# Optimization experiments

Measured on AMD Instinct MI355X. Metric: run time of the kernel, lower is better.

## Reference

```python
import jax, jax.numpy as jnp
from jax import lax

D_MODEL = 2048
BATCH = 1
SEQ = 16384
DEPTH = 1

HEAD_DIM = 128
ROPE_THETA = 10000.0
Q_BLOCK = 128
LN_EPS = 1e-5
DEEPNORM_ALPHA = (2 * DEPTH) ** 0.25
DEEPNORM_BETA = (8 * DEPTH) ** -0.25
FFN_HIDDEN = 256 * ((8 * D_MODEL // 3 + 255) // 256)

NSA_HEADS = 8
NSA_KV_GROUPS = 2
NSA_HPG = NSA_HEADS // NSA_KV_GROUPS
CMP_BLOCK = 32
CMP_STRIDE = 16
CMP_HIDDEN = 2 * HEAD_DIM
SEL_BLOCK = 64
SEL_TOPK = 16
WIN = 512

DIL_PATTERNS = ((128, 1), (512, 4), (2048, 16))
N_DIL = len(DIL_PATTERNS)
DIL_HPG = 4
DIL_HEADS = N_DIL * DIL_HPG

NSA_Q_W = NSA_HEADS * HEAD_DIM
NSA_KV_W = NSA_KV_GROUPS * HEAD_DIM
NSA_GATE_W = NSA_HEADS * 3
DIL_W = DIL_HEADS * HEAD_DIM
IN_SIZES = (NSA_Q_W, NSA_KV_W, NSA_KV_W, NSA_KV_W, NSA_KV_W, NSA_KV_W, NSA_KV_W, NSA_GATE_W,
            DIL_W, DIL_W, DIL_W, D_MODEL, D_MODEL)
IN_WIDTH = sum(IN_SIZES)
BRANCH_A_W = NSA_HEADS * HEAD_DIM
BRANCH_B_W = DIL_HPG * HEAD_DIM


def _layer_norm(x, g, b):
    xf = x.astype(jnp.float32)
    mu = jnp.mean(xf, -1, keepdims=True)
    var = jnp.mean(jnp.square(xf - mu), -1, keepdims=True)
    y = (xf - mu) * lax.rsqrt(var + LN_EPS) * g.astype(jnp.float32) + b.astype(jnp.float32)
    return y.astype(x.dtype)


def _swiglu(x, w_gate, w_up, w_down):
    return (jax.nn.silu(x @ w_gate) * (x @ w_up)) @ w_down


def _rope(x):
    s = x.shape[-2]
    inv = ROPE_THETA ** (-jnp.arange(0, HEAD_DIM, 2, dtype=jnp.float32) / HEAD_DIM)
    ang = jnp.arange(s, dtype=jnp.float32)[:, None] * inv[None, :]
    cos, sin = jnp.cos(ang), jnp.sin(ang)
    x1, x2 = jnp.split(x.astype(jnp.float32), 2, axis=-1)
    return jnp.concatenate([x1 * cos - x2 * sin, x2 * cos + x1 * sin], -1).astype(x.dtype)


def _masked_softmax(s, mask):
    s = jnp.where(mask, s, -jnp.inf)
    m = jnp.max(s, -1, keepdims=True)
    m = jnp.where(jnp.isfinite(m), m, 0.0)
    e = jnp.exp(s - m)
    d = jnp.sum(e, -1, keepdims=True)
    return e / jnp.where(d > 0, d, 1.0)


def _compress(t, pos, w1, w2):
    s = t.shape[2]
    n_cmp = (s - CMP_BLOCK) // CMP_STRIDE + 1
    idx = jnp.arange(n_cmp)[:, None] * CMP_STRIDE + jnp.arange(CMP_BLOCK)[None, :]
    blk = t[:, :, idx] + pos.astype(t.dtype)
    blk = blk.reshape(blk.shape[:3] + (CMP_BLOCK * HEAD_DIM,))
    return jax.nn.gelu(blk @ w1) @ w2


def _nsa(q, k_cmp, v_cmp, k_slc, v_slc, k_win, v_win, gate_logits,
         ck_pos, ck_w1, ck_w2, cv_pos, cv_w1, cv_w2):
    b, _, s, _ = q.shape
    G, HPG, dh = NSA_KV_GROUPS, NSA_HPG, HEAD_DIM
    scale = dh ** -0.5
    q_plain = q.reshape(b, G, HPG, s, dh)
    q_rot = _rope(q).reshape(b, G, HPG, s, dh)
    kc = _compress(k_cmp, ck_pos, ck_w1, ck_w2)
    vc = _compress(v_cmp, cv_pos, cv_w1, cv_w2)
    n_cmp = kc.shape[2]
    n_sel = s // SEL_BLOCK
    top = min(SEL_TOPK, n_sel)
    cmp_end = jnp.arange(n_cmp) * CMP_STRIDE + CMP_BLOCK - 1
    c0 = jnp.arange(n_cmp) * CMP_STRIDE
    s0 = jnp.arange(n_sel) * SEL_BLOCK
    overlap = jnp.clip(jnp.minimum(c0[:, None] + CMP_BLOCK, s0[None, :] + SEL_BLOCK)
                       - jnp.maximum(c0[:, None], s0[None, :]), 0)
    cmp_to_sel = overlap.astype(jnp.float32) / CMP_STRIDE
    ks = _rope(k_slc).reshape(b, G, n_sel, SEL_BLOCK, dh)
    vs = v_slc.reshape(b, G, n_sel, SEL_BLOCK, dh)
    pad = ((0, 0), (0, 0), (WIN, 0), (0, 0))
    kw = jnp.pad(_rope(k_win), pad)
    vw = jnp.pad(v_win, pad)
    gates = jax.nn.sigmoid(gate_logits.astype(jnp.float32)).reshape(b, s, G, HPG, 3).transpose(0, 2, 3, 1, 4)
    bi = jnp.arange(b)[:, None, None, None]
    gi = jnp.arange(G)[None, :, None, None]
    blk_id = jnp.arange(n_sel)

    def block(i):
        start = i * Q_BLOCK
        t = start + jnp.arange(Q_BLOCK)
        qc = lax.dynamic_slice_in_dim(q_plain, start, Q_BLOCK, axis=3)
        qr = lax.dynamic_slice_in_dim(q_rot, start, Q_BLOCK, axis=3)
        sc = jnp.einsum('bghqd,bgnd->bghqn', qc, kc).astype(jnp.float32) * scale
        pc = _masked_softmax(sc, cmp_end[None, :] <= t[:, None])
        o_cmp = jnp.einsum('bghqn,bgnd->bghqd', pc.astype(vc.dtype), vc)
        imp = jnp.einsum('bghqn,nj->bgqj', pc, cmp_to_sel)
        cur = t // SEL_BLOCK
        valid = blk_id[None, :] <= cur[:, None]
        forced = (blk_id[None, :] == 0) | (blk_id[None, :] == cur[:, None]) | (blk_id[None, :] == cur[:, None] - 1)
        imp = jnp.where(valid, jnp.where(forced, jnp.inf, imp), -jnp.inf)
        _, top_idx = lax.top_k(imp, top)
        k_sel = ks[bi, gi, top_idx].reshape(b, G, Q_BLOCK, top * SEL_BLOCK, dh)
        v_sel = vs[bi, gi, top_idx].reshape(b, G, Q_BLOCK, top * SEL_BLOCK, dh)
        kpos = (top_idx[..., None] * SEL_BLOCK + jnp.arange(SEL_BLOCK)).reshape(b, G, Q_BLOCK, top * SEL_BLOCK)
        sel_mask = kpos <= t[:, None]
        ssl = jnp.einsum('bghqd,bgqkd->bghqk', qr, k_sel).astype(jnp.float32) * scale
        ps = _masked_softmax(ssl, sel_mask[:, :, None])
        o_slc = jnp.einsum('bghqk,bgqkd->bghqd', ps.astype(v_sel.dtype), v_sel)
        kwb = lax.dynamic_slice_in_dim(kw, start, Q_BLOCK + WIN, axis=2)
        vwb = lax.dynamic_slice_in_dim(vw, start, Q_BLOCK + WIN, axis=2)
        wpos = start - WIN + jnp.arange(Q_BLOCK + WIN)
        wmask = (wpos[None, :] >= 0) & (wpos[None, :] <= t[:, None]) & (wpos[None, :] > t[:, None] - WIN)
        sw = jnp.einsum('bghqd,bgkd->bghqk', qr, kwb).astype(jnp.float32) * scale
        pw = _masked_softmax(sw, wmask)
        o_win = jnp.einsum('bghqk,bgkd->bghqd', pw.astype(vwb.dtype), vwb)
        g = lax.dynamic_slice_in_dim(gates, start, Q_BLOCK, axis=3)
        o = g[..., 0:1] * o_cmp + g[..., 1:2] * o_slc + g[..., 2:3] * o_win
        return o.astype(q.dtype)

    out = lax.map(block, jnp.arange(s // Q_BLOCK))
    return out.transpose(1, 0, 4, 2, 3, 5).reshape(b, s, NSA_HEADS * dh)


def _dilated(q, k, v):
    b, _, s, dh = q.shape
    scale = dh ** -0.5
    qg = q.reshape(b, N_DIL, DIL_HPG, s, dh)
    kg = k.reshape(b, N_DIL, DIL_HPG, s, dh)
    vg = v.reshape(b, N_DIL, DIL_HPG, s, dh)

    def block(i):
        start = i * Q_BLOCK
        t = start + jnp.arange(Q_BLOCK)
        qb = lax.dynamic_slice_in_dim(qg, start, Q_BLOCK, axis=3)
        outs, lses = [], []
        for gidx, (win, dil) in enumerate(DIL_PATTERNS):
            n_keys = win // dil + 1
            kpos = t[:, None] - dil * jnp.arange(n_keys)[None, :]
            idx = jnp.maximum(kpos, 0)
            kk = kg[:, gidx][:, :, idx]
            vv = vg[:, gidx][:, :, idx]
            sc = jnp.einsum('bhqd,bhqkd->bhqk', qb[:, gidx], kk).astype(jnp.float32) * scale
            sc = jnp.where(kpos >= 0, sc, -jnp.inf)
            lse = jax.nn.logsumexp(sc, axis=-1)
            p = jnp.exp(sc - lse[..., None])
            outs.append(jnp.einsum('bhqk,bhqkd->bhqd', p.astype(vv.dtype), vv).astype(jnp.float32))
            lses.append(lse)
        w = jax.nn.softmax(jnp.stack(lses), axis=0)
        o = jnp.sum(w[..., None] * jnp.stack(outs), axis=0)
        return o.astype(q.dtype)

    out = lax.map(block, jnp.arange(s // Q_BLOCK))
    return out.transpose(1, 0, 3, 2, 4).reshape(b, s, DIL_HPG * dh)


def _mixer(h, w_in, ck_pos, ck_w1, ck_w2, cv_pos, cv_w1, cv_w2, w_branch_a, w_branch_b, w_o):
    b, s, _ = h.shape
    proj = h @ w_in
    points, acc = [], 0
    for size in IN_SIZES[:-1]:
        acc += size
        points.append(acc)
    (q_a, kc, vc, ksl, vsl, kwn, vwn, g_nsa, q_b, k_b, v_b, g_a, g_b) = jnp.split(proj, points, axis=-1)

    def heads(t, n):
        return t.reshape(b, s, n, HEAD_DIM).transpose(0, 2, 1, 3)

    y_a = _nsa(heads(q_a, NSA_HEADS), heads(kc, NSA_KV_GROUPS), heads(vc, NSA_KV_GROUPS),
               heads(ksl, NSA_KV_GROUPS), heads(vsl, NSA_KV_GROUPS), heads(kwn, NSA_KV_GROUPS),
               heads(vwn, NSA_KV_GROUPS), g_nsa, ck_pos, ck_w1, ck_w2, cv_pos, cv_w1, cv_w2) @ w_branch_a
    y_b = _dilated(_rope(heads(q_b, DIL_HEADS)), _rope(heads(k_b, DIL_HEADS)), heads(v_b, DIL_HEADS)) @ w_branch_b
    merged = jax.nn.sigmoid(g_a) * y_a + jax.nn.sigmoid(g_b) * y_b
    return merged @ w_o


def setup_inputs(seed: int = 0) -> dict:
    key = jax.random.key(seed)
    ks = jax.random.split(key, 26)
    L = DEPTH

    def nrm(k, shape, scale):
        return jax.random.normal(k, shape, jnp.float32) * scale

    def gain(k):
        return 1.0 + nrm(k, (L, D_MODEL), 0.02)

    return {
        "x": nrm(ks[0], (BATCH, SEQ, D_MODEL), 1.0),
        "ffn1_w_gate": nrm(ks[1], (L, D_MODEL, FFN_HIDDEN), D_MODEL ** -0.5),
        "ffn1_w_up": nrm(ks[2], (L, D_MODEL, FFN_HIDDEN), D_MODEL ** -0.5),
        "ffn1_w_down": nrm(ks[3], (L, FFN_HIDDEN, D_MODEL), DEEPNORM_BETA * FFN_HIDDEN ** -0.5),
        "ln_ffn1_g": gain(ks[4]),
        "ln_ffn1_b": nrm(ks[5], (L, D_MODEL), 0.02),
        "w_in": nrm(ks[6], (L, D_MODEL, IN_WIDTH), D_MODEL ** -0.5),
        "cmp_k_pos": nrm(ks[7], (L, CMP_BLOCK, HEAD_DIM), 0.1),
        "cmp_k_w1": nrm(ks[8], (L, CMP_BLOCK * HEAD_DIM, CMP_HIDDEN), (CMP_BLOCK * HEAD_DIM) ** -0.5),
        "cmp_k_w2": nrm(ks[9], (L, CMP_HIDDEN, HEAD_DIM), CMP_HIDDEN ** -0.5),
        "cmp_v_pos": nrm(ks[10], (L, CMP_BLOCK, HEAD_DIM), 0.1),
        "cmp_v_w1": nrm(ks[11], (L, CMP_BLOCK * HEAD_DIM, CMP_HIDDEN), (CMP_BLOCK * HEAD_DIM) ** -0.5),
        "cmp_v_w2": nrm(ks[12], (L, CMP_HIDDEN, HEAD_DIM), CMP_HIDDEN ** -0.5),
        "w_branch_a": nrm(ks[13], (L, BRANCH_A_W, D_MODEL), BRANCH_A_W ** -0.5),
        "w_branch_b": nrm(ks[14], (L, BRANCH_B_W, D_MODEL), BRANCH_B_W ** -0.5),
        "w_o": nrm(ks[15], (L, D_MODEL, D_MODEL), DEEPNORM_BETA * D_MODEL ** -0.5),
        "ln_mix_g": gain(ks[16]),
        "ln_mix_b": nrm(ks[17], (L, D_MODEL), 0.02),
        "ffn2_w_gate": nrm(ks[18], (L, D_MODEL, FFN_HIDDEN), D_MODEL ** -0.5),
        "ffn2_w_up": nrm(ks[19], (L, D_MODEL, FFN_HIDDEN), D_MODEL ** -0.5),
        "ffn2_w_down": nrm(ks[20], (L, FFN_HIDDEN, D_MODEL), DEEPNORM_BETA * FFN_HIDDEN ** -0.5),
        "ln_ffn2_g": gain(ks[21]),
        "ln_ffn2_b": nrm(ks[22], (L, D_MODEL), 0.02),
    }
# ... rest of the reference not shown
```

## Files before the change

kernel.hip:

```cpp
#include <hip/hip_runtime.h>
#include <hip/hip_cooperative_groups.h>
#include <cstdio>
#include <cstdint>
#include <cmath>
namespace cg = cooperative_groups;

#define LAS __attribute__((address_space(3)))
typedef unsigned short bf16_t;
typedef short bf16x8 __attribute__((ext_vector_type(8)));
typedef short s16x4 __attribute__((ext_vector_type(4)));
typedef float f32x4 __attribute__((ext_vector_type(4)));
typedef float f32x2 __attribute__((ext_vector_type(2)));
typedef unsigned u32x4 __attribute__((ext_vector_type(4)));
typedef unsigned u32x2 __attribute__((ext_vector_type(2)));

constexpr int S = 16384, DM = 2048, FF = 5632, NGU = 2 * FF, NWIN = 11520, WIN_SRC = 11288, PLD = 6144, NOLD = 1536;
constexpr float ALPHA = 1.189207115002721f;
constexpr float LN_EPS = 1e-5f;
constexpr float SL2 = 0.08838834764831845f * 1.4426950408889634f;
constexpr int PC_QA = 0, PC_KC = 1024, PC_VC = 1280, PC_QB = 1536, PC_KB = 3072, PC_VB = 4608;
constexpr size_t MiB = 1u << 20;
constexpr size_t WS_WAB = 1 * MiB, WS_WO = 13 * MiB, WS_CW1K = 21 * MiB, WS_CW1V = 23 * MiB, WS_CW2K = 25 * MiB, WS_CW2V = 25 * MiB + 65536, WS_CBIAS = 25 * MiB + 131072;
constexpr size_t WS_KC = 26 * MiB, WS_VC = 26 * MiB + 524288, WS_GN = 27 * MiB;
constexpr size_t WS_HF = 32 * MiB, WS_HB = 160 * MiB, WS_BIG = 224 * MiB;
constexpr size_t WS_GU = WS_BIG, WS_DN = WS_BIG + 44 * MiB, WS_ACT = WS_BIG + 66 * MiB;
constexpr size_t WS_PROJ = WS_BIG, WS_KSLF = WS_BIG + 192 * MiB, WS_VSLF = WS_BIG + 200 * MiB, WS_KWNF = WS_BIG + 208 * MiB, WS_VWNF = WS_BIG + 216 * MiB, WS_ROPE = WS_BIG + 224 * MiB;
constexpr size_t WS_WIN = 466 * MiB, WS_NSAOUT = 466 * MiB, WS_END = 514 * MiB;

constexpr int VROW = 288, VBUF_BYTES = 32 * VROW;
constexpr int IMP_LD = 260;
constexpr int OUT_OFF = VBUF_BYTES + 4 * IMP_LD * 4 + 256 + 512;
constexpr int WAVE_LDS = OUT_OFF + 4096;
constexpr int LDS_BYTES = 147456;
static_assert(8 * WAVE_LDS + 16 <= LDS_BYTES && 131072 <= LDS_BYTES, "LDS map");

typedef __bf16 bf16x2_t __attribute__((ext_vector_type(2)));
__device__ __forceinline__ unsigned cvt_pk_bf16(float lo, float hi) { f32x2 v = {lo, hi}; bf16x2_t b = __builtin_convertvector(v, bf16x2_t); return __builtin_bit_cast(unsigned, b); }
__device__ __forceinline__ float bf2f(unsigned short b) { return __uint_as_float(((unsigned)b) << 16); }
__device__ __forceinline__ float bflo(unsigned w) { return __uint_as_float(w << 16); }
__device__ __forceinline__ float bfhi(unsigned w) { return __uint_as_float(w & 0xffff0000u); }
// ... 143 lines not shown
    const float* res; float* out; float a, b;
    __device__ __forceinline__ void operator()(const pg8::Acc& acc, const pg8::Unit& u, int wr, int wc, int fr, int fq) const {
        const int row0 = u.pm * 256 + wr * 64 + fr, col0 = u.pn * 256 + wc * 32 + 4 * fq;
#pragma unroll
        for (int ai = 0; ai < 2; ++ai)
#pragma unroll
            for (int m = 0; m < 4; ++m) {
                const size_t off = (size_t)(row0 + ai * 128 + m * 16) * DM + col0;
#pragma unroll
                for (int bj = 0; bj < 2; ++bj)
#pragma unroll
                    for (int n = 0; n < 2; ++n) { const f32x4 r = *(const f32x4*)(res + off + bj * 128 + n * 16); *(f32x4*)(out + off + bj * 128 + n * 16) = r * a + acc[ai][bj][m][n] * b; }
            }
    }
};
struct EpiWin {
    static constexpr bool PERM = true;
    bf16_t* proj; bf16_t* sigg; bf16_t* gn; const float* cs; bf16_t* kslf;
    __device__ __forceinline__ void operator()(const pg8::Acc& acc, const pg8::Unit& u, int wr, int wc, int fr, int fq) const {
        const int tile = u.pn, row0 = u.pm * 256 + wr * 64 + fr, cw = wc * 32 + 8 * fq;
        if (tile < 28) {
            const bool rope = (tile == 6) | (tile == 8) | (tile >= 10 && tile < 22);
            const int dcol = (tile < 6 ? tile : tile - 4) * 256;
            if (!rope) {
                if (tile == 7 || tile == 9) {
                    unsigned char* VF = (unsigned char*)kslf + (tile == 7 ? (size_t)8 << 20 : (size_t)24 << 20);
#pragma unroll
                    for (int ai = 0; ai < 2; ++ai)
#pragma unroll
                        for (int m = 0; m < 4; ++m) {
                            const int row = row0 + ai * 128 + m * 16, kp = row & 31;
                            const size_t rbase = (size_t)(row >> 5) * 4096 + (size_t)(((kp >> 2) & 3) * 16) * 8 + 4 * (kp >> 4) + (kp & 3);
#pragma unroll
                            for (int bj = 0; bj < 2; ++bj) {
                                const u32x2 w = pack8_fp8(acc[ai][bj][m][0], acc[ai][bj][m][1]);
                                unsigned char* vb = VF + (size_t)bj * 512 * 4096 + rbase + (size_t)(cw >> 4) * 512 + (size_t)(cw & 15) * 8;
                                vb[0] = (unsigned char)(w.x & 0xffu); vb[8] = (unsigned char)((w.x >> 8) & 0xffu); vb[16] = (unsigned char)((w.x >> 16) & 0xffu); vb[24] = (unsigned char)(w.x >> 24);
                                vb[32] = (unsigned char)(w.y & 0xffu); vb[40] = (unsigned char)((w.y >> 8) & 0xffu); vb[48] = (unsigned char)((w.y >> 16) & 0xffu); vb[56] = (unsigned char)(w.y >> 24);
                            }
                        }
                } else {
#pragma unroll
                    for (int ai = 0; ai < 2; ++ai)
#pragma unroll
                        for (int m = 0; m < 4; ++m)
#pragma unroll
                            for (int bj = 0; bj < 2; ++bj)
                                *(u32x4*)(proj + (size_t)(row0 + ai * 128 + m * 16) * PLD + dcol + bj * 128 + cw) = pack8(acc[ai][bj][m][0], acc[ai][bj][m][1]);
                }
            } else {
                const int head = cw >> 6, d = cw & 63;
                const bool frag = (tile == 6) | (tile == 8);
                unsigned char* KF = (unsigned char*)kslf + (tile == 6 ? (size_t)0 : (size_t)16 << 20); const float* sn = cs + (size_t)S * 64;
#pragma unroll
                for (int ai = 0; ai < 2; ++ai)
#pragma unroll
                    for (int m = 0; m < 4; ++m) {
                        const int row = row0 + ai * 128 + m * 16;
                        f32x4 o1[2], o2[2];
#pragma unroll
                        for (int n = 0; n < 2; ++n) {
                            const f32x4 c = *(const f32x4*)(cs + (size_t)row * 64 + d + 4 * n), sv = *(const f32x4*)(sn + (size_t)row * 64 + d + 4 * n);
                            const f32x4 x1 = acc[ai][0][m][n], x2 = acc[ai][1][m][n];
                            o1[n] = x1 * c - x2 * sv; o2[n] = x2 * c + x1 * sv;
                        }
                        if (frag) {
                            unsigned char* kb = KF + ((size_t)head * 1024 + (row >> 4)) * 2048 + (size_t)(d >> 5) * 512 + (size_t)(((d >> 3) & 3) * 16 + (row & 15)) * 8;
                            *(u32x2*)kb = pack8_fp8(o1[0], o1[1]); *(u32x2*)(kb + 1024) = pack8_fp8(o2[0], o2[1]);
                        } else {
                            bf16_t* p = proj + (size_t)row * PLD + dcol + head * 128 + d;
                            *(u32x4*)p = pack8(o1[0], o1[1]); *(u32x4*)(p + 64) = pack8(o2[0], o2[1]);
                        }
                        if (m & 1) asm volatile("" ::: "memory");
                    }
            }
        } else if (tile < 44) {
#pragma unroll
            for (int ai = 0; ai < 2; ++ai)
#pragma unroll
                for (int m = 0; m < 4; ++m)
#pragma unroll
                    for (int bj = 0; bj < 2; ++bj) {
                        f32x4 v[2];
// ... 35 lines not shown
                    const u32x4 gv = *(const u32x4*)(sg + (size_t)row * 4096 + col);
                    u32x4 pv = (u32x4){0u, 0u, 0u, 0u}; if (!FIRST) pv = *(const u32x4*)(O + (size_t)row * DM + col);
                    f32x4 v[2];
#pragma unroll
                    for (int n = 0; n < 2; ++n) {
                        const unsigned g0 = n ? gv.z : gv.x, g1 = n ? gv.w : gv.y, p0 = n ? pv.z : pv.x, p1 = n ? pv.w : pv.y;
                        const f32x4 y = acc[ai][bj][m][n];
                        v[n][0] = bflo(p0) + bflo(g0) * y[0]; v[n][1] = bfhi(p0) + bfhi(g0) * y[1];
                        v[n][2] = bflo(p1) + bflo(g1) * y[2]; v[n][3] = bfhi(p1) + bfhi(g1) * y[3];
                    }
                    *(u32x4*)(O + (size_t)row * DM + col) = pack8(v[0], v[1]);
                }
    }
};

__device__ __forceinline__ void tr_item(const float* W, int ldw, int k0, int scol0, int nvalid, bf16_t* WT, int ldt, int drow0, int dk0, LAS float* scr, int lane) {
    const int c = lane & 31;
    float v[32];
#pragma unroll
    for (int i = 0; i < 32; ++i) { const int kk = 2 * i + (lane >> 5); v[i] = (c < nvalid) ? W[(size_t)(k0 + kk) * ldw + scol0 + c] : 0.f; }
#pragma unroll
    for (int i = 0; i < 32; ++i) { const int kk = 2 * i + (lane >> 5); scr[kk * 33 + c] = v[i]; }
    asm volatile("s_waitcnt lgkmcnt(0)" ::: "memory");
    const int c8 = lane & 7;
#pragma unroll
    for (int j = 0; j < 4; ++j) { const int n = (lane >> 3) + 8 * j; const LAS float* s = scr + (8 * c8) * 33 + n;
        u32x4 o; o.x = cvt_pk_bf16(s[0 * 33], s[1 * 33]); o.y = cvt_pk_bf16(s[2 * 33], s[3 * 33]); o.z = cvt_pk_bf16(s[4 * 33], s[5 * 33]); o.w = cvt_pk_bf16(s[6 * 33], s[7 * 33]);
        *(u32x4*)(WT + (size_t)(drow0 + n) * ldt + dk0 + 8 * c8) = o; }
    asm volatile("s_waitcnt lgkmcnt(0)" ::: "memory");
}
__device__ __forceinline__ int win_src_col(int r) {
    if (r >= WIN_SRC) return -1;
    if (r >= 11264) return 2560 + (r - 11264);
    const int tile = r >> 8; int j = r & 255;
    const bool rope = (tile == 6) | (tile == 8) | (tile >= 10 && tile < 22);
    if (rope) { const int q = j >> 6, d = j & 63; j = (q & 1) * 128 + (q >> 1) * 64 + d; }
    const int c = tile * 256 + j;
    return c < 2560 ? c : c + 24;
}
__device__ __forceinline__ void conv_ffn(const float* Wg, const float* Wu, const float* Wd, bf16_t* GU, bf16_t* DN, LAS float* scr, int gw, int ngw, int lane) {
    constexpr int I_G = 32 * 176;
    for (int it = gw; it < 2 * I_G; it += ngw) { const int which = it / I_G, r = it % I_G, kb = r / 176, nb = r % 176, c0 = nb * 32;
        tr_item(which ? Wu : Wg, FF, kb * 64, c0, 32, GU, DM, 256 * (c0 >> 7) + (c0 & 127) + which * 128, kb * 64, scr, lane); }
    for (int it = gw; it < 88 * 64; it += ngw) { const int kb = it / 64, nb = it % 64; tr_item(Wd, DM, kb * 64, nb * 32, 32, DN, FF, nb * 32, kb * 64, scr, lane); }
}
__device__ __forceinline__ void ln_rows(const float* in, float* outf, bf16_t* outb, const float* g, const float* b, int gw, int ngw, int lane) {
    f32x4 gv[8], bv[8];
#pragma unroll
    for (int j = 0; j < 8; ++j) { gv[j] = *(const f32x4*)(g + 4 * (lane + 64 * j)); bv[j] = *(const f32x4*)(b + 4 * (lane + 64 * j)); }
    for (int row = gw; row < S; row += ngw) {
        const float* xr = in + (size_t)row * DM; f32x4 v[8]; float s = 0.f;
#pragma unroll
        for (int j = 0; j < 8; ++j) { v[j] = *(const f32x4*)(xr + 4 * (lane + 64 * j)); s += (v[j][0] + v[j][1]) + (v[j][2] + v[j][3]); }
        const float mean = wave_sum(s) * (1.f / DM); float s2 = 0.f;
#pragma unroll
        for (int j = 0; j < 8; ++j) { v[j] = v[j] - mean; s2 += (v[j][0] * v[j][0] + v[j][1] * v[j][1]) + (v[j][2] * v[j][2] + v[j][3] * v[j][3]); }
        const float rstd = 1.f / sqrtf(wave_sum(s2) * (1.f / DM) + LN_EPS);
#pragma unroll
        for (int j = 0; j < 8; ++j) { const f32x4 o = v[j] * rstd * gv[j] + bv[j];
            *(f32x4*)(outf + (size_t)row * DM + 4 * (lane + 64 * j)) = o;
            if (outb) { u32x2 w; w.x = cvt_pk_bf16(o[0], o[1]); w.y = cvt_pk_bf16(o[2], o[3]); *(u32x2*)(outb + (size_t)row * DM + 4 * (lane + 64 * j)) = w; } }
    }
}

struct AState { float m, l; f32x4 o[8]; };
__device__ __forceinline__ void astate_init(AState& s) { s.m = -1e30f; s.l = 0.f;
#pragma unroll
    for (int i = 0; i < 8; ++i) s.o[i] = (f32x4){0.f, 0.f, 0.f, 0.f}; }
__device__ __forceinline__ int clampi(int v, int lo, int hi) { return v < lo ? lo : (v > hi ? hi : v); }

__device__ __forceinline__ void load_k(bf16x8 (&kf)[2][4], const bf16_t* __restrict__ Kb, int ld, int pos0, int dpos, int posmax, int l16, int kq) {
#pragma unroll
    for (int T = 0; T < 2; ++T) { const int p = clampi(pos0 + dpos * (16 * T + l16), 0, posmax); const bf16_t* kp = Kb + (size_t)p * ld + 8 * kq;
#pragma unroll
        for (int s = 0; s < 4; ++s) kf[T][s] = *(const bf16x8*)(kp + 32 * s); }
// ... 211 lines not shown
            for (int j = 0; j < 8; ++j) st.o[j] = st.o[j] * alpha;
        }
        f32x4 pa, pb; float ps = 0.f;
#pragma unroll
        for (int j = 0; j < 4; ++j) { pa[j] = vd[j] ? __builtin_amdgcn_exp2f(sc[j] - st.m + 4.f) : 0.f; pb[j] = vd[4 + j] ? __builtin_amdgcn_exp2f(sc[4 + j] - st.m + 4.f) : 0.f; ps += pa[j] + pb[j]; }
        st.l += ps;
        const u32x2 pw = pack8_fp8(pa, pb);
        const i64_t pf = __builtin_bit_cast(i64_t, pw);
#pragma unroll
        for (int db = 0; db < 8; ++db) st.o[db] = __builtin_amdgcn_mfma_f32_16x16x32_fp8_fp8(vf[db], pf, st.o[db], 0, 0, 0);
        dcur = dnext;
    }
}
__device__ __forceinline__ float quad_total(float v) { v += __shfl_xor(v, 16); v += __shfl_xor(v, 32); return v; }

__device__ __forceinline__ void dilated_unit(int unit, const bf16_t* proj, bf16_t* nsaout, LAS unsigned char* vbuf, int lane) {
    const int l16 = lane & 15, kq = lane >> 4;
    const int hg = unit & 3, r16 = (unit >> 2) & 15, ut = unit >> 6;
    const int t0 = r16 + 256 * ut, tc = t0 + 16 * l16;
    AState st; astate_init(st);
#pragma unroll 1
    for (int pt = 0; pt < 3; ++pt) {
        const int d = pt == 0 ? 1 : (pt == 1 ? 4 : 16), head = 4 * pt + hg;
        const bf16_t* qrow = proj + (size_t)tc * PLD + PC_QB + head * 128 + 8 * kq;
        bf16x8 qf[4];
#pragma unroll
        for (int s = 0; s < 4; ++s) qf[s] = *(const bf16x8*)(qrow + 32 * s);
        const int nk = 129 + 240 / d, nsteps = (nk + 31) >> 5;
        const int lo = tc - 128 * d < 0 ? 0 : tc - 128 * d, hi = tc;
        const int base = t0 - 128 * d;
        const int i0 = base < 0 ? (-base + d - 1) / (32 * d) : 0;
        auto desc = [&](int i) { return base + 32 * d * (i0 + i); };
        attn_run<0, false>(qf, proj + PC_KB + head * 128, proj + PC_VB + head * 128, PLD, d, S - 1, desc, nsteps - i0, lo, hi, 0, st, vbuf, lane);
    }
    const float lt = quad_total(st.l), inv = lt > 0.f ? 1.f / lt : 0.f;
    bf16_t* op = nsaout + (size_t)tc * NOLD + 1024 + hg * 128 + 4 * kq;
#pragma unroll
    for (int db = 0; db < 8; ++db) { const f32x4 o = st.o[db] * inv; u32x2 w; w.x = cvt_pk_bf16(o[0], o[1]); w.y = cvt_pk_bf16(o[2], o[3]); *(u32x2*)(op + 16 * db) = w; }
}

__device__ __forceinline__ void compress_unit(int unit, const bf16_t* proj, const bf16_t* w1t, const bf16_t* w2t, const float* bias, bf16_t* outc, LAS unsigned char* scr, int lane) {
    const int l16 = lane & 15, kq = lane >> 4;
    const int rt = unit & 63, g = (unit >> 6) & 1, kv = unit >> 7;
    const bf16_t* raw = proj + (kv ? PC_VC : PC_KC) + 128 * g;
    const int n = 16 * rt + l16;
    f32x4 acc[16];
#pragma unroll
    for (int i = 0; i < 16; ++i) acc[i] = (f32x4){0.f, 0.f, 0.f, 0.f};
#pragma unroll 2
    for (int s = 0; s < 128; ++s) {
        const int tok = clampi(16 * n + (s >> 2), 0, S - 1);
        const bf16x8 af = *(const bf16x8*)(raw + (size_t)tok * PLD + (s & 3) * 32 + 8 * kq);
#pragma unroll
        for (int ct = 0; ct < 16; ++ct) { const bf16x8 bfr = *(const bf16x8*)(w1t + (size_t)(16 * ct + l16) * 4096 + 32 * s + 8 * kq);
            acc[ct] = __builtin_amdgcn_mfma_f32_16x16x32_bf16(af, bfr, acc[ct], 0, 0, 0); }
    }
#pragma unroll
    for (int ct = 0; ct < 16; ++ct) { const float bb = bias[16 * ct + l16];
#pragma unroll
        for (int r = 0; r < 4; ++r) { const float x = acc[ct][r] + bb; const float u2 = 1.5957691216f * (x + 0.044715f * x * x * x); const float gl = x * fsigmoid(u2);
            *(LAS bf16_t*)(scr + (4 * kq + r) * 528 + (16 * ct + l16) * 2) = (bf16_t)(cvt_pk_bf16(gl, 0.f) & 0xffffu); } }
    asm volatile("s_waitcnt lgkmcnt(0)" ::: "memory");
    f32x4 o2[8];
#pragma unroll
    for (int i = 0; i < 8; ++i) o2[i] = (f32x4){0.f, 0.f, 0.f, 0.f};
#pragma unroll
    for (int s = 0; s < 8; ++s) {
        const bf16x8 af = *(const LAS bf16x8*)(scr + l16 * 528 + (32 * s + 8 * kq) * 2);
#pragma unroll
// ... 177 lines not shown
    const int wave_s = __builtin_amdgcn_readfirstlane(threadIdx.x >> 6);
#define PHASE_WS unsigned long long wsv_ = (unsigned long long)P.ws; asm volatile("" : "+s"(wsv_)); unsigned char* ws = (unsigned char*)(__attribute__((address_space(1))) unsigned char*)wsv_; unsigned z_ = 0u; asm volatile("" : "+v"(z_)); const int tid = wave_s * 64 + (int)__builtin_amdgcn_mbcnt_hi(~0u, __builtin_amdgcn_mbcnt_lo(~0u, z_)); \
    const int lane = tid & 63, wave = __builtin_amdgcn_readfirstlane(tid >> 6), G = gridDim.x, gw = blockIdx.x * 8 + wave, ngw = G * 8; \
    const size_t gtid = (size_t)blockIdx.x * 512 + tid, gthreads = (size_t)G * 512; \
    LAS unsigned char* wl = lds + wave * WAVE_LDS; LAS float* scr = (LAS float*)wl; (void)lane; (void)gw; (void)ngw; (void)gtid; (void)gthreads; (void)wl; (void)scr
#define WAB ((bf16_t*)(ws + WS_WAB))
#define WO ((bf16_t*)(ws + WS_WO))
#define CW1K ((bf16_t*)(ws + WS_CW1K))
#define CW1V ((bf16_t*)(ws + WS_CW1V))
#define CW2K ((bf16_t*)(ws + WS_CW2K))
#define CW2V ((bf16_t*)(ws + WS_CW2V))
#define CBIAS ((float*)(ws + WS_CBIAS))
#define KC ((bf16_t*)(ws + WS_KC))
#define VC ((bf16_t*)(ws + WS_VC))
#define GN ((bf16_t*)(ws + WS_GN))
#define HF ((float*)(ws + WS_HF))
#define HB ((bf16_t*)(ws + WS_HB))
#define GU ((bf16_t*)(ws + WS_GU))
#define DN ((bf16_t*)(ws + WS_DN))
#define ACT ((bf16_t*)(ws + WS_ACT))
#define PROJ ((bf16_t*)(ws + WS_PROJ))
#define KSLF ((bf16_t*)(ws + WS_KSLF))
#define VSLF ((bf16_t*)(ws + WS_VSLF))
#define KWNF ((bf16_t*)(ws + WS_KWNF))
#define VWNF ((bf16_t*)(ws + WS_VWNF))
#define RCOS ((float*)(ws + WS_ROPE))
#define RSIN ((float*)(ws + WS_ROPE) + (size_t)S * 64)
#define WINT ((bf16_t*)(ws + WS_WIN))
#define NSAOUT ((bf16_t*)(ws + WS_NSAOUT))
#define SIGG ((bf16_t*)P.out)
    pg8::StaticOrder SO;
#define CG_SYNC() do { asm volatile("s_waitcnt vmcnt(0) lgkmcnt(0)" ::: "memory"); grid.sync(); \
        if (__builtin_amdgcn_readfirstlane(threadIdx.x >> 6) == 0) { __builtin_amdgcn_fence(__ATOMIC_ACQUIRE, "agent"); asm volatile("s_waitcnt vmcnt(0)" ::: "memory"); } \
        __syncthreads(); } while (0)
    volatile LAS unsigned* xst = (volatile LAS unsigned*)(lds + 8 * WAVE_LDS);
    if (threadIdx.x < 2) xst[threadIdx.x] = 0u;
    __syncthreads();
    const XcdBarrier xbar = xcd_barrier_post((unsigned*)P.ws, xst);
#define GRID_SYNC() do { asm volatile("s_waitcnt vmcnt(0) lgkmcnt(0)" ::: "memory"); unsigned zz_ = 0u; asm volatile("" : "+v"(zz_)); \
        xcd_barrier(xbar, wave_s * 64 + (int)__builtin_amdgcn_mbcnt_hi(~0u, __builtin_amdgcn_mbcnt_lo(~0u, zz_))); } while (0)

    { PHASE_WS;
        conv_ffn(P.in[1], P.in[2], P.in[3], GU, DN, scr, gw, ngw, lane);
        for (int it = gw; it < 32 * 360; it += ngw) { const int kb = it / 360, nb = it % 360, dr = nb * 32; const int sc = win_src_col(dr);
            tr_item(P.in[6], WIN_SRC, kb * 64, sc < 0 ? 0 : sc, sc < 0 ? 0 : (dr == 11264 ? 24 : 32), WINT, DM, dr, kb * 64, scr, lane); }
        for (int it = gw; it < 16 * 64; it += ngw) { const int kb = it / 64, nb = it % 64; tr_item(P.in[13], DM, kb * 64, nb * 32, 32, WAB, 1024, nb * 32, kb * 64, scr, lane); }
        for (int it = gw; it < 8 * 64; it += ngw) { const int kb = it / 64, nb = it % 64; tr_item(P.in[14], DM, kb * 64, nb * 32, 32, WAB + (size_t)DM * 1024, 512, nb * 32, kb * 64, scr, lane); }
        for (int it = gw; it < 32 * 64; it += ngw) { const int kb = it / 64, nb = it % 64; tr_item(P.in[15], DM, kb * 64, nb * 32, 32, WO, DM, nb * 32, kb * 64, scr, lane); }
        for (int it = gw; it < 2 * 64 * 8; it += ngw) { const int w = it / 512, r = it % 512, kb = r / 8, nb = r % 8; tr_item(w ? P.in[11] : P.in[8], 256, kb * 64, nb * 32, 32, w ? CW1V : CW1K, 4096, nb * 32, kb * 64, scr, lane); }
        for (int it = gw; it < 2 * 4 * 4; it += ngw) { const int w = it / 16, r = it % 16, kb = r / 4, nb = r % 4; tr_item(w ? P.in[12] : P.in[9], 128, kb * 64, nb * 32, 32, w ? CW2V : CW2K, 256, nb * 32, kb * 64, scr, lane); }
        { const float* x = P.in[0];
            for (size_t i = gtid; i < (size_t)S * DM / 8; i += gthreads) { const f32x4 a = *(const f32x4*)(x + 8 * i), b = *(const f32x4*)(x + 8 * i + 4); *(u32x4*)(HB + 8 * i) = pack8(a, b); } }
        for (int o = gw; o < 512; o += ngw) { const int w = o >> 8, c = o & 255; const float* pos = w ? P.in[10] : P.in[7]; const float* w1 = w ? P.in[11] : P.in[8];
            float s = 0.f; for (int kk = lane; kk < 4096; kk += 64) s += pos[kk] * w1[(size_t)kk * 256 + c];
            s = wave_sum(s); if (lane == 0) CBIAS[o] = s; }
    }
    CG_SYNC();
    { PHASE_WS; pg8::Gemm g{HB, GU, S, NGU, DM, DM, DM}; SO.init(S, NGU, G, (int)blockIdx.x); EpiSwiglu E{ACT}; pg8::gemm_phase(lds, g, SO, E, tid); }
    GRID_SYNC();
    { PHASE_WS; pg8::Gemm g{ACT, DN, S, DM, FF, FF, FF}; SO.init(S, DM, G, (int)blockIdx.x); EpiResF32 E{P.in[0], HF, ALPHA, 0.5f}; pg8::gemm_phase(lds, g, SO, E, tid); }
    GRID_SYNC();
    { PHASE_WS;
        ln_rows(HF, HF, HB, P.in[4], P.in[5], gw, ngw, lane);
        for (size_t i = gtid; i < (size_t)S * 64; i += gthreads) { const int t = (int)(i >> 6), j = (int)(i & 63); const float ang = (float)t * P.inv_freq[j]; RCOS[i] = cosf(ang); RSIN[i] = sinf(ang); }
    }
    GRID_SYNC();
    { PHASE_WS; pg8::Gemm g{HB, WINT, S, NWIN, DM, DM, DM}; SO.init(S, NWIN, G, (int)blockIdx.x); EpiWin E{PROJ, SIGG, GN, RCOS, KSLF}; pg8::gemm_phase(lds, g, SO, E, tid); }
    GRID_SYNC();
    { PHASE_WS;
        if (wave == 0) { for (int u = blockIdx.x; u < 256; u += G) { const int kv = u >> 7; compress_unit(u, PROJ, kv ? CW1V : CW1K, kv ? CW2V : CW2K, CBIAS + 256 * kv, kv ? VC : KC, wl, lane); } }
        else { for (int u = blockIdx.x * 7 + (wave - 1); u < 4096; u += G * 7) dilated_unit(u, PROJ, NSAOUT, wl, lane); }
    }
    GRID_SYNC();
    { PHASE_WS;
      if ((G & 7) == 0) {
          const int bx = blockIdx.x, x = bx & 7, g = x & 1, wj = ((bx >> 3) * 4 + (x >> 1)) * 8 + wave, nwj = (G >> 1) * 8;
          for (int tb = wj; tb < 4096; tb += nwj) nsa_unit(2 * tb + g, PROJ, KC, VC, GN, RCOS, RSIN, KSLF, VSLF, KWNF, VWNF, NSAOUT, wl, lane);
      } else { for (int u = gw; u < 8192; u += ngw) nsa_unit(u, PROJ, KC, VC, GN, RCOS, RSIN, KSLF, VSLF, KWNF, VWNF, NSAOUT, wl, lane); } }
    GRID_SYNC();
    { PHASE_WS; SO.init(S, DM, G, (int)blockIdx.x);
      { pg8::Gemm g{NSAOUT, WAB, S, DM, 1024, NOLD, 1024}; EpiGate<true> E{SIGG, HB}; pg8::gemm_phase(lds, g, SO, E, tid); }
      { pg8::Gemm g{NSAOUT + 1024, WAB + (size_t)DM * 1024, S, DM, 512, NOLD, 512}; EpiGate<false> E{SIGG + 2048, HB}; pg8::gemm_phase(lds, g, SO, E, tid); } }
    GRID_SYNC();
    { PHASE_WS; pg8::Gemm g{HB, WO, S, DM, DM, DM, DM}; SO.init(S, DM, G, (int)blockIdx.x); EpiResF32 E{HF, HF, ALPHA, 1.0f}; pg8::gemm_phase(lds, g, SO, E, tid); }
    GRID_SYNC();
    { PHASE_WS;
        ln_rows(HF, HF, HB, P.in[16], P.in[17], gw, ngw, lane);
        conv_ffn(P.in[18], P.in[19], P.in[20], GU, DN, scr, gw, ngw, lane);
    }
    GRID_SYNC();
    { PHASE_WS; pg8::Gemm g{HB, GU, S, NGU, DM, DM, DM}; SO.init(S, NGU, G, (int)blockIdx.x); EpiSwiglu E{ACT}; pg8::gemm_phase(lds, g, SO, E, tid); }
    GRID_SYNC();
    { PHASE_WS; pg8::Gemm g{ACT, DN, S, DM, FF, FF, FF}; SO.init(S, DM, G, (int)blockIdx.x); EpiResF32 E{HF, P.out, ALPHA, 0.5f}; pg8::gemm_phase(lds, g, SO, E, tid); }
    GRID_SYNC();
    { PHASE_WS; (void)ws; ln_rows(P.out, P.out, nullptr, P.in[21], P.in[22], gw, ngw, lane); }
}

extern "C" void kernel_launch(void* const* d_in, const int* in_sizes, int n_in, void* d_out, int out_size, void* d_ws, size_t ws_size, hipStream_t stream) {
    static int grid = 0;
    if (grid == 0) {
        if (n_in != 23 || out_size != S * DM || ws_size < WS_END) { fprintf(stderr, "kernel_launch: unexpected shapes (n_in %d out %d ws %zu, need %zu)\n", n_in, out_size, ws_size, (size_t)WS_END); grid = -1; return; }
        int dev = 0, cus = 0, per_cu = 0;
        hipGetDevice(&dev); hipDeviceGetAttribute(&cus, hipDeviceAttributeMultiprocessorCount, dev);
        if (hipFuncSetAttribute((const void*)fwd_megakernel, hipFuncAttributeMaxDynamicSharedMemorySize, LDS_BYTES) != hipSuccess) { fprintf(stderr, "kernel_launch: hipFuncSetAttribute failed\n"); grid = -1; return; }
        if (hipOccupancyMaxActiveBlocksPerMultiprocessor(&per_cu, (const void*)fwd_megakernel, 512, LDS_BYTES) != hipSuccess || per_cu < 1) { fprintf(stderr, "kernel_launch: occupancy query failed (%d)\n", per_cu); (void)hipGetLastError(); per_cu = 1; }
        grid = cus * per_cu;
    }
    if (grid < 0) return;
// ... 10 lines not shown
```

Before: 4.262 ms.

## Store dilated K/V in deinterleaved fragment layout and fold LayerNorm into GEMM epilogues

The input-projection epilogue now writes the dilated-attention K and V heads into a per-dilation deinterleaved, MFMA-fragment-ordered bf16 buffer. Each dilation phase then reads contiguous 32-key blocks through attn_run_frag instead of strided gathers through LDS, which also halves the projection row pitch. The LayerNorm passes no longer write the fp32 normalized rows. They store only per-row mean and rstd, and the residual GEMM epilogues recompute the normalized values from the pre-norm buffer. The compress weight transpose also emits a fragment layout so its B loads are contiguous. The costs are more complex scatter stores in the epilogue and extra gain/bias/stat loads in the residual epilogues.

```diff
diff --git a/kernel.hip b/kernel.hip
--- a/kernel.hip
+++ b/kernel.hip
@@ -14,16 +14,17 @@
 typedef unsigned u32x4 __attribute__((ext_vector_type(4)));
 typedef unsigned u32x2 __attribute__((ext_vector_type(2)));
 
-constexpr int S = 16384, DM = 2048, FF = 5632, NGU = 2 * FF, NWIN = 11520, WIN_SRC = 11288, PLD = 6144, NOLD = 1536;
+constexpr int S = 16384, DM = 2048, FF = 5632, NGU = 2 * FF, NWIN = 11520, WIN_SRC = 11288, PLD = 3072, NOLD = 1536;
 constexpr float ALPHA = 1.189207115002721f;
 constexpr float LN_EPS = 1e-5f;
 constexpr float SL2 = 0.08838834764831845f * 1.4426950408889634f;
-constexpr int PC_QA = 0, PC_KC = 1024, PC_VC = 1280, PC_QB = 1536, PC_KB = 3072, PC_VB = 4608;
+constexpr int PC_QA = 0, PC_KC = 1024, PC_VC = 1280, PC_QB = 1536;
 constexpr size_t MiB = 1u << 20;
 constexpr size_t WS_WAB = 1 * MiB, WS_WO = 13 * MiB, WS_CW1K = 21 * MiB, WS_CW1V = 23 * MiB, WS_CW2K = 25 * MiB, WS_CW2V = 25 * MiB + 65536, WS_CBIAS = 25 * MiB + 131072;
-constexpr size_t WS_KC = 26 * MiB, WS_VC = 26 * MiB + 524288, WS_GN = 27 * MiB;
+constexpr size_t WS_KC = 26 * MiB, WS_VC = 26 * MiB + 524288, WS_GN = 27 * MiB, WS_ST1 = 28 * MiB, WS_ST2 = 28 * MiB + 131072;
 constexpr size_t WS_HF = 32 * MiB, WS_HB = 160 * MiB, WS_BIG = 224 * MiB;
 constexpr size_t WS_GU = WS_BIG, WS_DN = WS_BIG + 44 * MiB, WS_ACT = WS_BIG + 66 * MiB;
+constexpr size_t WS_KBF = WS_BIG + 96 * MiB, WS_VBF = WS_BIG + 144 * MiB;
 constexpr size_t WS_PROJ = WS_BIG, WS_KSLF = WS_BIG + 192 * MiB, WS_VSLF = WS_BIG + 200 * MiB, WS_KWNF = WS_BIG + 208 * MiB, WS_VWNF = WS_BIG + 216 * MiB, WS_ROPE = WS_BIG + 224 * MiB;
 constexpr size_t WS_WIN = 466 * MiB, WS_NSAOUT = 466 * MiB, WS_END = 514 * MiB;
 
@@ -197,9 +198,31 @@
             }
     }
 };
+struct EpiResLnF32 {
+    static constexpr bool PERM = false;
+    const float* pre; const float* stats; const float* g; const float* beta; float* out; float a, b;
+    __device__ __forceinline__ void operator()(const pg8::Acc& acc, const pg8::Unit& u, int wr, int wc, int fr, int fq) const {
+        const int row0 = u.pm * 256 + wr * 64 + fr, col0 = u.pn * 256 + wc * 32 + 4 * fq;
+#pragma unroll
+        for (int ai = 0; ai < 2; ++ai)
+#pragma unroll
+            for (int m = 0; m < 4; ++m) {
+                const int row = row0 + ai * 128 + m * 16; const size_t off = (size_t)row * DM + col0;
+                const f32x2 st = *(const f32x2*)(stats + 2 * (size_t)row);
+#pragma unroll
+                for (int bj = 0; bj < 2; ++bj)
+#pragma unroll
+                    for (int n = 0; n < 2; ++n) { const int co = bj * 128 + n * 16;
+                        const f32x4 r = *(const f32x4*)(pre + off + co), gv = *(const f32x4*)(g + col0 + co), bv = *(const f32x4*)(beta + col0 + co);
+                        const f32x4 h = (r - st.x) * st.y * gv + bv;
+                        *(f32x4*)(out + off + co) = h * a + acc[ai][bj][m][n] * b; }
+                if (m & 1) asm volatile("" ::: "memory");
+            }
+    }
+};
 struct EpiWin {
     static constexpr bool PERM = true;
-    bf16_t* proj; bf16_t* sigg; bf16_t* gn; const float* cs; bf16_t* kslf;
+    bf16_t* proj; bf16_t* sigg; bf16_t* gn; const float* cs; bf16_t* kslf; bf16_t* kbf;
     __device__ __forceinline__ void operator()(const pg8::Acc& acc, const pg8::Unit& u, int wr, int wc, int fr, int fq) const {
         const int tile = u.pn, row0 = u.pm * 256 + wr * 64 + fr, cw = wc * 32 + 8 * fq;
         if (tile < 28) {
@@ -222,6 +245,22 @@
                                 vb[32] = (unsigned char)(w.y & 0xffu); vb[40] = (unsigned char)((w.y >> 8) & 0xffu); vb[48] = (unsigned char)((w.y >> 16) & 0xffu); vb[56] = (unsigned char)(w.y >> 24);
                             }
                         }
+                } else if (tile >= 22) {
+                    bf16_t* VB = kbf + ((size_t)24 << 20);
+#pragma unroll
+                    for (int ai = 0; ai < 2; ++ai)
+#pragma unroll
+                        for (int m = 0; m < 4; ++m) {
+                            const int row = row0 + ai * 128 + m * 16;
+#pragma unroll
+                            for (int bj = 0; bj < 2; ++bj) {
+                                const int hd = 2 * (tile - 22) + bj, sh = 2 * (hd >> 2), tp = ((row & ((1 << sh) - 1)) << (14 - sh)) + (row >> sh), kp = tp & 31;
+                                const u32x4 w = pack8(acc[ai][bj][m][0], acc[ai][bj][m][1]);
+                                bf16_t* vb = VB + (((size_t)hd * 512 + (tp >> 5)) * 8 + (cw >> 4)) * 512 + (size_t)(((kp >> 2) & 3) * 16 + (cw & 15)) * 8 + 4 * (kp >> 4) + (kp & 3);
+                                vb[0] = (bf16_t)(w.x & 0xffffu); vb[8] = (bf16_t)(w.x >> 16); vb[16] = (bf16_t)(w.y & 0xffffu); vb[24] = (bf16_t)(w.y >> 16);
+                                vb[32] = (bf16_t)(w.z & 0xffffu); vb[40] = (bf16_t)(w.z >> 16); vb[48] = (bf16_t)(w.w & 0xffffu); vb[56] = (bf16_t)(w.w >> 16);
+                            }
+                        }
                 } else {
 #pragma unroll
                     for (int ai = 0; ai < 2; ++ai)
@@ -250,6 +289,10 @@
                         if (frag) {
                             unsigned char* kb = KF + ((size_t)head * 1024 + (row >> 4)) * 2048 + (size_t)(d >> 5) * 512 + (size_t)(((d >> 3) & 3) * 16 + (row & 15)) * 8;
                             *(u32x2*)kb = pack8_fp8(o1[0], o1[1]); *(u32x2*)(kb + 1024) = pack8_fp8(o2[0], o2[1]);
+                        } else if (tile >= 16) {
+                            const int hd = 2 * (tile - 16) + head, sh = 2 * (hd >> 2), tp = ((row & ((1 << sh) - 1)) << (14 - sh)) + (row >> sh);
+                            bf16_t* kb = kbf + ((size_t)hd * 1024 + (tp >> 4)) * 2048 + (size_t)(d >> 5) * 512 + (size_t)(((d >> 3) & 3) * 16 + (tp & 15)) * 8;
+                            *(u32x4*)kb = pack8(o1[0], o1[1]); *(u32x4*)(kb + 1024) = pack8(o2[0], o2[1]);
                         } else {
                             bf16_t* p = proj + (size_t)row * PLD + dcol + head * 128 + d;
                             *(u32x4*)p = pack8(o1[0], o1[1]); *(u32x4*)(p + 64) = pack8(o2[0], o2[1]);
@@ -315,6 +358,7 @@
     }
 };
 
+template <bool FRAG = false>
 __device__ __forceinline__ void tr_item(const float* W, int ldw, int k0, int scol0, int nvalid, bf16_t* WT, int ldt, int drow0, int dk0, LAS float* scr, int lane) {
     const int c = lane & 31;
     float v[32];
@@ -327,7 +371,8 @@
 #pragma unroll
     for (int j = 0; j < 4; ++j) { const int n = (lane >> 3) + 8 * j; const LAS float* s = scr + (8 * c8) * 33 + n;
         u32x4 o; o.x = cvt_pk_bf16(s[0 * 33], s[1 * 33]); o.y = cvt_pk_bf16(s[2 * 33], s[3 * 33]); o.z = cvt_pk_bf16(s[4 * 33], s[5 * 33]); o.w = cvt_pk_bf16(s[6 * 33], s[7 * 33]);
-        *(u32x4*)(WT + (size_t)(drow0 + n) * ldt + dk0 + 8 * c8) = o; }
+        if (FRAG) { const int c = drow0 + n, k = dk0 + 8 * c8; *(u32x4*)(WT + ((size_t)((c >> 4) * (ldt >> 5) + (k >> 5)) * 64 + ((k >> 3) & 3) * 16 + (c & 15)) * 8) = o; }
+        else *(u32x4*)(WT + (size_t)(drow0 + n) * ldt + dk0 + 8 * c8) = o; }
     asm volatile("s_waitcnt lgkmcnt(0)" ::: "memory");
 }
 __device__ __forceinline__ int win_src_col(int r) {
@@ -345,7 +390,7 @@
         tr_item(which ? Wu : Wg, FF, kb * 64, c0, 32, GU, DM, 256 * (c0 >> 7) + (c0 & 127) + which * 128, kb * 64, scr, lane); }
     for (int it = gw; it < 88 * 64; it += ngw) { const int kb = it / 64, nb = it % 64; tr_item(Wd, DM, kb * 64, nb * 32, 32, DN, FF, nb * 32, kb * 64, scr, lane); }
 }
-__device__ __forceinline__ void ln_rows(const float* in, float* outf, bf16_t* outb, const float* g, const float* b, int gw, int ngw, int lane) {
+__device__ __forceinline__ void ln_rows(const float* in, float* outf, bf16_t* outb, const float* g, const float* b, int gw, int ngw, int lane, float* stats = nullptr) {
     f32x4 gv[8], bv[8];
 #pragma unroll
     for (int j = 0; j < 8; ++j) { gv[j] = *(const f32x4*)(g + 4 * (lane + 64 * j)); bv[j] = *(const f32x4*)(b + 4 * (lane + 64 * j)); }
@@ -357,9 +402,10 @@
 #pragma unroll
         for (int j = 0; j < 8; ++j) { v[j] = v[j] - mean; s2 += (v[j][0] * v[j][0] + v[j][1] * v[j][1]) + (v[j][2] * v[j][2] + v[j][3] * v[j][3]); }
         const float rstd = 1.f / sqrtf(wave_sum(s2) * (1.f / DM) + LN_EPS);
+        if (stats && lane == 0) *(f32x2*)(stats + 2 * (size_t)row) = (f32x2){mean, rstd};
 #pragma unroll
         for (int j = 0; j < 8; ++j) { const f32x4 o = v[j] * rstd * gv[j] + bv[j];
-            *(f32x4*)(outf + (size_t)row * DM + 4 * (lane + 64 * j)) = o;
+            if (outf) *(f32x4*)(outf + (size_t)row * DM + 4 * (lane + 64 * j)) = o;
             if (outb) { u32x2 w; w.x = cvt_pk_bf16(o[0], o[1]); w.y = cvt_pk_bf16(o[2], o[3]); *(u32x2*)(outb + (size_t)row * DM + 4 * (lane + 64 * j)) = w; } }
     }
 }
@@ -601,24 +647,25 @@
 }
 __device__ __forceinline__ float quad_total(float v) { v += __shfl_xor(v, 16); v += __shfl_xor(v, 32); return v; }
 
-__device__ __forceinline__ void dilated_unit(int unit, const bf16_t* proj, bf16_t* nsaout, LAS unsigned char* vbuf, int lane) {
+__device__ __forceinline__ void dilated_unit(int unit, const bf16_t* proj, const bf16_t* kbf, bf16_t* nsaout, int lane) {
     const int l16 = lane & 15, kq = lane >> 4;
     const int hg = unit & 3, r16 = (unit >> 2) & 15, ut = unit >> 6;
     const int t0 = r16 + 256 * ut, tc = t0 + 16 * l16;
+    const bf16_t* vbf = kbf + ((size_t)24 << 20);
     AState st; astate_init(st);
 #pragma unroll 1
     for (int pt = 0; pt < 3; ++pt) {
-        const int d = pt == 0 ? 1 : (pt == 1 ? 4 : 16), head = 4 * pt + hg;
+        const int sh = 2 * pt, head = 4 * pt + hg;
         const bf16_t* qrow = proj + (size_t)tc * PLD + PC_QB + head * 128 + 8 * kq;
         bf16x8 qf[4];
 #pragma unroll
         for (int s = 0; s < 4; ++s) qf[s] = *(const bf16x8*)(qrow + 32 * s);
-        const int nk = 129 + 240 / d, nsteps = (nk + 31) >> 5;
-        const int lo = tc - 128 * d < 0 ? 0 : tc - 128 * d, hi = tc;
-        const int base = t0 - 128 * d;
-        const int i0 = base < 0 ? (-base + d - 1) / (32 * d) : 0;
-        auto desc = [&](int i) { return base + 32 * d * (i0 + i); };
-        attn_run<0, false>(qf, proj + PC_KB + head * 128, proj + PC_VB + head * 128, PLD, d, S - 1, desc, nsteps - i0, lo, hi, 0, st, vbuf, lane);
+        const int base = (r16 & ((1 << sh) - 1)) << (14 - sh), u0 = t0 >> sh, ui = u0 + (16 >> sh) * l16;
+        const int lo = base + (ui - 128 < 0 ? 0 : ui - 128), hi = base + ui;
+        const int first = (base + (u0 - 128 < 0 ? 0 : u0 - 128)) >> 5, last = (base + u0 + 15 * (16 >> sh)) >> 5;
+        unsigned long long hoff = (unsigned long long)head * S * 128; asm volatile("" : "+s"(hoff));
+        auto desc = [&](int i) { return 32 * (first + i); };
+        attn_run_frag<0, false>(qf, kbf + hoff, vbf + hoff, desc, last - first + 1, lo, hi, 0, st, lane);
     }
     const float lt = quad_total(st.l), inv = lt > 0.f ? 1.f / lt : 0.f;
     bf16_t* op = nsaout + (size_t)tc * NOLD + 1024 + hg * 128 + 4 * kq;
@@ -639,7 +686,7 @@
         const int tok = clampi(16 * n + (s >> 2), 0, S - 1);
         const bf16x8 af = *(const bf16x8*)(raw + (size_t)tok * PLD + (s & 3) * 32 + 8 * kq);
 #pragma unroll
-        for (int ct = 0; ct < 16; ++ct) { const bf16x8 bfr = *(const bf16x8*)(w1t + (size_t)(16 * ct + l16) * 4096 + 32 * s + 8 * kq);
+        for (int ct = 0; ct < 16; ++ct) { const bf16x8 bfr = *(const bf16x8*)(w1t + ((size_t)(ct * 128 + s) * 64 + lane) * 8);
             acc[ct] = __builtin_amdgcn_mfma_f32_16x16x32_bf16(af, bfr, acc[ct], 0, 0, 0); }
     }
 #pragma unroll
@@ -847,6 +894,8 @@
 #define KC ((bf16_t*)(ws + WS_KC))
 #define VC ((bf16_t*)(ws + WS_VC))
 #define GN ((bf16_t*)(ws + WS_GN))
+#define ST1 ((float*)(ws + WS_ST1))
+#define ST2 ((float*)(ws + WS_ST2))
 #define HF ((float*)(ws + WS_HF))
 #define HB ((bf16_t*)(ws + WS_HB))
 #define GU ((bf16_t*)(ws + WS_GU))
@@ -854,6 +903,8 @@
 #define ACT ((bf16_t*)(ws + WS_ACT))
 #define PROJ ((bf16_t*)(ws + WS_PROJ))
 #define KSLF ((bf16_t*)(ws + WS_KSLF))
+#define KBF ((bf16_t*)(ws + WS_KBF))
+#define VBF ((bf16_t*)(ws + WS_VBF))
 #define VSLF ((bf16_t*)(ws + WS_VSLF))
 #define KWNF ((bf16_t*)(ws + WS_KWNF))
 #define VWNF ((bf16_t*)(ws + WS_VWNF))
@@ -880,7 +931,7 @@
         for (int it = gw; it < 16 * 64; it += ngw) { const int kb = it / 64, nb = it % 64; tr_item(P.in[13], DM, kb * 64, nb * 32, 32, WAB, 1024, nb * 32, kb * 64, scr, lane); }
         for (int it = gw; it < 8 * 64; it += ngw) { const int kb = it / 64, nb = it % 64; tr_item(P.in[14], DM, kb * 64, nb * 32, 32, WAB + (size_t)DM * 1024, 512, nb * 32, kb * 64, scr, lane); }
         for (int it = gw; it < 32 * 64; it += ngw) { const int kb = it / 64, nb = it % 64; tr_item(P.in[15], DM, kb * 64, nb * 32, 32, WO, DM, nb * 32, kb * 64, scr, lane); }
-        for (int it = gw; it < 2 * 64 * 8; it += ngw) { const int w = it / 512, r = it % 512, kb = r / 8, nb = r % 8; tr_item(w ? P.in[11] : P.in[8], 256, kb * 64, nb * 32, 32, w ? CW1V : CW1K, 4096, nb * 32, kb * 64, scr, lane); }
+        for (int it = gw; it < 2 * 64 * 8; it += ngw) { const int w = it / 512, r = it % 512, kb = r / 8, nb = r % 8; tr_item<true>(w ? P.in[11] : P.in[8], 256, kb * 64, nb * 32, 32, w ? CW1V : CW1K, 4096, nb * 32, kb * 64, scr, lane); }
         for (int it = gw; it < 2 * 4 * 4; it += ngw) { const int w = it / 16, r = it % 16, kb = r / 4, nb = r % 4; tr_item(w ? P.in[12] : P.in[9], 128, kb * 64, nb * 32, 32, w ? CW2V : CW2K, 256, nb * 32, kb * 64, scr, lane); }
         { const float* x = P.in[0];
             for (size_t i = gtid; i < (size_t)S * DM / 8; i += gthreads) { const f32x4 a = *(const f32x4*)(x + 8 * i), b = *(const f32x4*)(x + 8 * i + 4); *(u32x4*)(HB + 8 * i) = pack8(a, b); } }
@@ -894,15 +945,15 @@
     { PHASE_WS; pg8::Gemm g{ACT, DN, S, DM, FF, FF, FF}; SO.init(S, DM, G, (int)blockIdx.x); EpiResF32 E{P.in[0], HF, ALPHA, 0.5f}; pg8::gemm_phase(lds, g, SO, E, tid); }
     GRID_SYNC();
     { PHASE_WS;
-        ln_rows(HF, HF, HB, P.in[4], P.in[5], gw, ngw, lane);
+        ln_rows(HF, nullptr, HB, P.in[4], P.in[5], gw, ngw, lane, ST1);
         for (size_t i = gtid; i < (size_t)S * 64; i += gthreads) { const int t = (int)(i >> 6), j = (int)(i & 63); const float ang = (float)t * P.inv_freq[j]; RCOS[i] = cosf(ang); RSIN[i] = sinf(ang); }
     }
     GRID_SYNC();
-    { PHASE_WS; pg8::Gemm g{HB, WINT, S, NWIN, DM, DM, DM}; SO.init(S, NWIN, G, (int)blockIdx.x); EpiWin E{PROJ, SIGG, GN, RCOS, KSLF}; pg8::gemm_phase(lds, g, SO, E, tid); }
+    { PHASE_WS; pg8::Gemm g{HB, WINT, S, NWIN, DM, DM, DM}; SO.init(S, NWIN, G, (int)blockIdx.x); EpiWin E{PROJ, SIGG, GN, RCOS, KSLF, KBF}; pg8::gemm_phase(lds, g, SO, E, tid); }
     GRID_SYNC();
     { PHASE_WS;
         if (wave == 0) { for (int u = blockIdx.x; u < 256; u += G) { const int kv = u >> 7; compress_unit(u, PROJ, kv ? CW1V : CW1K, kv ? CW2V : CW2K, CBIAS + 256 * kv, kv ? VC : KC, wl, lane); } }
-        else { for (int u = blockIdx.x * 7 + (wave - 1); u < 4096; u += G * 7) dilated_unit(u, PROJ, NSAOUT, wl, lane); }
+        else { for (int u = blockIdx.x * 7 + (wave - 1); u < 4096; u += G * 7) dilated_unit(u, PROJ, KBF, NSAOUT, lane); }
     }
     GRID_SYNC();
     { PHASE_WS;
@@ -915,16 +966,16 @@
       { pg8::Gemm g{NSAOUT, WAB, S, DM, 1024, NOLD, 1024}; EpiGate<true> E{SIGG, HB}; pg8::gemm_phase(lds, g, SO, E, tid); }
       { pg8::Gemm g{NSAOUT + 1024, WAB + (size_t)DM * 1024, S, DM, 512, NOLD, 512}; EpiGate<false> E{SIGG + 2048, HB}; pg8::gemm_phase(lds, g, SO, E, tid); } }
     GRID_SYNC();
-    { PHASE_WS; pg8::Gemm g{HB, WO, S, DM, DM, DM, DM}; SO.init(S, DM, G, (int)blockIdx.x); EpiResF32 E{HF, HF, ALPHA, 1.0f}; pg8::gemm_phase(lds, g, SO, E, tid); }
+    { PHASE_WS; pg8::Gemm g{HB, WO, S, DM, DM, DM, DM}; SO.init(S, DM, G, (int)blockIdx.x); EpiResLnF32 E{HF, ST1, P.in[4], P.in[5], HF, ALPHA, 1.0f}; pg8::gemm_phase(lds, g, SO, E, tid); }
     GRID_SYNC();
     { PHASE_WS;
-        ln_rows(HF, HF, HB, P.in[16], P.in[17], gw, ngw, lane);
+        ln_rows(HF, nullptr, HB, P.in[16], P.in[17], gw, ngw, lane, ST2);
         conv_ffn(P.in[18], P.in[19], P.in[20], GU, DN, scr, gw, ngw, lane);
     }
     GRID_SYNC();
     { PHASE_WS; pg8::Gemm g{HB, GU, S, NGU, DM, DM, DM}; SO.init(S, NGU, G, (int)blockIdx.x); EpiSwiglu E{ACT}; pg8::gemm_phase(lds, g, SO, E, tid); }
     GRID_SYNC();
-    { PHASE_WS; pg8::Gemm g{ACT, DN, S, DM, FF, FF, FF}; SO.init(S, DM, G, (int)blockIdx.x); EpiResF32 E{HF, P.out, ALPHA, 0.5f}; pg8::gemm_phase(lds, g, SO, E, tid); }
+    { PHASE_WS; pg8::Gemm g{ACT, DN, S, DM, FF, FF, FF}; SO.init(S, DM, G, (int)blockIdx.x); EpiResLnF32 E{HF, ST2, P.in[16], P.in[17], P.out, ALPHA, 0.5f}; pg8::gemm_phase(lds, g, SO, E, tid); }
     GRID_SYNC();
     { PHASE_WS; (void)ws; ln_rows(P.out, P.out, nullptr, P.in[21], P.in[22], gw, ngw, lane); }
 }
```

After: 4.205 ms. No clear change (-1.3%).
